# Kernel optimization log

Measured on AMD Instinct MI355X. Metric: run time of the kernel, lower is better.

The kernel has to match this reference:

```python
"""Hybrid bidirectional encoder block: parallel neighbourhood-attention and multi-head-latent-attention
branches on a shared RMS-normalised input, merged by per-channel sigmoid gates (Griffin-style),
followed by a squared-ReLU MLP. Sixteen learned meta tokens are prepended and dropped at the end.

Inputs:
  x            (BATCH, SEQ, D_MODEL)            float32
  meta         (N_META, D_MODEL)
  norm_mix     (DEPTH, D_MODEL)
  w_in         (DEPTH, D_MODEL, D_IN)           single combined input projection
  na_rpb       (DEPTH, NA_HEADS, 2*NA_WIN_H-1, 2*NA_WIN_W-1)
  mla_q_norm   (DEPTH, MLA_Q_RANK)
  w_uq         (DEPTH, MLA_Q_RANK, MLA_HEADS*(MLA_NOPE_DIM+MLA_ROPE_DIM))
  mla_kv_norm  (DEPTH, MLA_KV_RANK)
  w_ukv        (DEPTH, MLA_KV_RANK, MLA_HEADS*(MLA_NOPE_DIM+MLA_V_DIM))
  w_na_out     (DEPTH, NA_W, D_MODEL)
  w_mla_out    (DEPTH, MLA_W, D_MODEL)
  w_out        (DEPTH, D_MODEL, D_MODEL)
  norm_ffn     (DEPTH, D_MODEL)
  w_ff1        (DEPTH, D_MODEL, D_FF)
  w_ff2        (DEPTH, D_FF, D_MODEL)
  norm_final   (D_MODEL,)
Output: (BATCH, SEQ, D_MODEL)
"""
import jax, jax.numpy as jnp
from jax import lax
import numpy as np

D_MODEL = 1024
BATCH = 4
SEQ = 4096
DEPTH = 1

N_META = 16
GRID_W = 64
NA_HEADS = 8
NA_HEAD_DIM = 64
NA_WIN_H = 8
NA_WIN_W = 16
NA_QBLK_W = 16
NA_KBLK_W = 32
NA_W = NA_HEADS * NA_HEAD_DIM
MLA_HEADS = 8
MLA_NOPE_DIM = 64
MLA_ROPE_DIM = 32
MLA_V_DIM = 64
MLA_Q_RANK = 384
MLA_KV_RANK = 256
MLA_QBLK = 128
MLA_W = MLA_HEADS * MLA_V_DIM
ROPE_THETA = 10000.0
D_FF = 4 * D_MODEL
EPS = 1e-6

IN_SIZES = (NA_W, NA_W, NA_W, MLA_Q_RANK, MLA_KV_RANK, MLA_ROPE_DIM, D_MODEL, D_MODEL)
D_IN = sum(IN_SIZES)
IN_SPLITS = tuple(int(s) for s in np.cumsum(IN_SIZES)[:-1])


def rmsnorm(x, g):
    xf = x.astype(jnp.float32)
    y = xf * lax.rsqrt(jnp.mean(xf * xf, axis=-1, keepdims=True) + EPS)
    return (y * g.astype(jnp.float32)).astype(x.dtype)


def rope(x, cos, sin):
    half = x.shape[-1] // 2
    x1, x2 = x[..., :half], x[..., half:]
    return jnp.concatenate([x1 * cos - x2 * sin, x2 * cos + x1 * sin], axis=-1).astype(x.dtype)


def neighborhood_attention(q, k, v, rpb):
    """q,k,v: (B, L, H, dh), L = N_META + n_tok. Grid tokens attend to a clamped
    kh x NA_WIN_W window of grid neighbours plus all meta tokens; meta tokens attend
    to meta tokens. rpb: (H, 2*NA_WIN_H-1, 2*NA_WIN_W-1) bias over the 2-D offset."""
    B, L, H, dh = q.shape
    n_tok = L - N_META
    rows = n_tok // GRID_W
    kh = min(NA_WIN_H, rows)
    scale = dh ** -0.5
    qm, km, vm = q[:, :N_META], k[:, :N_META], v[:, :N_META]
    qg = q[:, N_META:].reshape(B, rows, GRID_W, H, dh)
    kg = k[:, N_META:].reshape(B, rows, GRID_W, H, dh)
    vg = v[:, N_META:].reshape(B, rows, GRID_W, H, dh)

    s_m = jnp.einsum('bqhd,bkhd->bhqk', qm, km, preferred_element_type=jnp.float32) * scale
    p_m = jax.nn.softmax(s_m, axis=-1).astype(vm.dtype)
    out_meta = jnp.einsum('bhqk,bkhd->bqhd', p_m, vm)

    n_cb = GRID_W // NA_QBLK_W
    qcol = np.arange(GRID_W).reshape(n_cb, NA_QBLK_W)
    cstart = np.clip(qcol - NA_WIN_W // 2, 0, GRID_W - NA_WIN_W)
    kb0 = np.clip(np.arange(n_cb) * NA_QBLK_W - NA_WIN_W // 2, 0, GRID_W - NA_KBLK_W)
    kcol = kb0[:, None] + np.arange(NA_KBLK_W)
    kc = kcol[:, None, :]
    cvalid = (kc >= cstart[..., None]) & (kc < cstart[..., None] + NA_WIN_W)
    dc_idx = np.clip(kc - qcol[:, :, None] + NA_WIN_W - 1, 0, 2 * NA_WIN_W - 2)
    bias_c = rpb.astype(jnp.float32)[:, :, dc_idx]
    cvalid_b = jnp.asarray(cvalid)[None, None, :, :, None, :]

    def row_block(r):
        rs = jnp.clip(r - kh // 2, 0, rows - kh)
        k_rows = lax.dynamic_slice_in_dim(kg, rs, kh, axis=1)
        v_rows = lax.dynamic_slice_in_dim(vg, rs, kh, axis=1)
        k_blk = k_rows[:, :, kcol]
        v_blk = v_rows[:, :, kcol]
        q_row = lax.dynamic_index_in_dim(qg, r, axis=1, keepdims=False)
        q_row = q_row.reshape(B, n_cb, NA_QBLK_W, H, dh)
        s_grid = jnp.einsum('bnqhd,banchd->bhnqac', q_row, k_blk,
                            preferred_element_type=jnp.float32) * scale
        dr_idx = rs + jnp.arange(kh) - r + NA_WIN_H - 1
        bias = bias_c[:, dr_idx].transpose(0, 2, 3, 1, 4)
        s_grid = jnp.where(cvalid_b, s_grid + bias[None], -jnp.inf)
        s_grid = s_grid.reshape(B, H, n_cb, NA_QBLK_W, kh * NA_KBLK_W)
        s_meta = jnp.einsum('bnqhd,bmhd->bhnqm', q_row, km,
                            preferred_element_type=jnp.float32) * scale
        p = jax.nn.softmax(jnp.concatenate([s_meta, s_grid], axis=-1), axis=-1).astype(v.dtype)
        p_meta = p[..., :N_META]
        p_grid = p[..., N_META:].reshape(B, H, n_cb, NA_QBLK_W, kh, NA_KBLK_W)
        out = (jnp.einsum('bhnqm,bmhd->bnqhd', p_meta, vm)
               + jnp.einsum('bhnqac,banchd->bnqhd', p_grid, v_blk))
        return out.reshape(B, GRID_W, H, dh)

    out_grid = lax.map(row_block, jnp.arange(rows))
    out_grid = out_grid.transpose(1, 0, 2, 3, 4).reshape(B, n_tok, H, dh)
    return jnp.concatenate([out_meta, out_grid], axis=1)


def mla_attention(c_q, c_kv, k_rope_raw, q_norm, w_uq, kv_norm, w_ukv, cos, sin):
    """Bidirectional multi-head latent attention. c_q: (B,L,MLA_Q_RANK), c_kv: (B,L,MLA_KV_RANK),
    k_rope_raw: (B,L,MLA_ROPE_DIM) shared across heads. Returns (B, L, MLA_W)."""
    B, L, _ = c_q.shape
    H = MLA_HEADS
    q = (rmsnorm(c_q, q_norm) @ w_uq).reshape(B, L, H, MLA_NOPE_DIM + MLA_ROPE_DIM)
    q_nope = q[..., :MLA_NOPE_DIM]
    q_rope = rope(q[..., MLA_NOPE_DIM:], cos[:, None, :], sin[:, None, :])
    kv = (rmsnorm(c_kv, kv_norm) @ w_ukv).reshape(B, L, H, MLA_NOPE_DIM + MLA_V_DIM)
    k_nope, v = kv[..., :MLA_NOPE_DIM], kv[..., MLA_NOPE_DIM:]
    k_rope = rope(k_rope_raw, cos, sin)
    scale = (MLA_NOPE_DIM + MLA_ROPE_DIM) ** -0.5

    def attend(qn, qr):
        s = (jnp.einsum('bqhd,bkhd->bhqk', qn, k_nope, preferred_element_type=jnp.float32)
             + jnp.einsum('bqhr,bkr->bhqk', qr, k_rope, preferred_element_type=jnp.float32)) * scale
        p = jax.nn.softmax(s, axis=-1).astype(v.dtype)
        return jnp.einsum('bhqk,bkhd->bqhd', p, v)

    out_meta = attend(q_nope[:, :N_META], q_rope[:, :N_META])
    n_tok = L - N_META
    n_blk = n_tok // MLA_QBLK
    qn_b = q_nope[:, N_META:].reshape(B, n_blk, MLA_QBLK, H, MLA_NOPE_DIM).swapaxes(0, 1)
    qr_b = q_rope[:, N_META:].reshape(B, n_blk, MLA_QBLK, H, MLA_ROPE_DIM).swapaxes(0, 1)
    out_blk = lax.map(lambda t: attend(t[0], t[1]), (qn_b, qr_b))
    out_blk = out_blk.swapaxes(0, 1).reshape(B, n_tok, H, MLA_V_DIM)
    return jnp.concatenate([out_meta, out_blk], axis=1).reshape(B, L, MLA_W)


def setup_inputs(seed: int = 0) -> dict:
    key = jax.random.key(seed)
    ks = jax.random.split(key, 18)
    f32 = jnp.float32

    def w(k, shape, fan_in):
        return jax.random.normal(k, shape, f32) * (fan_in ** -0.5)

    def gain(k, shape):
        return 1.0 + 0.05 * jax.random.normal(k, shape, f32)

    return {
        "x": jax.random.normal(ks[0], (BATCH, SEQ, D_MODEL), f32),
        "meta": jax.random.normal(ks[1], (N_META, D_MODEL), f32),
        "norm_mix": gain(ks[2], (DEPTH, D_MODEL)),
        "w_in": w(ks[3], (DEPTH, D_MODEL, D_IN), D_MODEL),
        "na_rpb": 0.1 * jax.random.normal(ks[4], (DEPTH, NA_HEADS, 2 * NA_WIN_H - 1, 2 * NA_WIN_W - 1), f32),
        "mla_q_norm": gain(ks[5], (DEPTH, MLA_Q_RANK)),
        "w_uq": w(ks[6], (DEPTH, MLA_Q_RANK, MLA_HEADS * (MLA_NOPE_DIM + MLA_ROPE_DIM)), MLA_Q_RANK),
        "mla_kv_norm": gain(ks[7], (DEPTH, MLA_KV_RANK)),
        "w_ukv": w(ks[8], (DEPTH, MLA_KV_RANK, MLA_HEADS * (MLA_NOPE_DIM + MLA_V_DIM)), MLA_KV_RANK),
        "w_na_out": w(ks[9], (DEPTH, NA_W, D_MODEL), NA_W),
        "w_mla_out": w(ks[10], (DEPTH, MLA_W, D_MODEL), MLA_W),
        "w_out": w(ks[11], (DEPTH, D_MODEL, D_MODEL), D_MODEL),
        "norm_ffn": gain(ks[12], (DEPTH, D_MODEL)),
        "w_ff1": w(ks[13], (DEPTH, D_MODEL, D_FF), D_MODEL),
        "w_ff2": w(ks[14], (DEPTH, D_FF, D_MODEL), D_FF),
        "norm_final": gain(ks[15], (D_MODEL,)),
    }


def reference(x, meta, norm_mix, w_in, na_rpb, mla_q_norm, w_uq, mla_kv_norm, w_ukv,
              w_na_out, w_mla_out, w_out, norm_ffn, w_ff1, w_ff2, norm_final):
    B, S, D = x.shape
    h = jnp.concatenate([jnp.broadcast_to(meta.astype(x.dtype)[None], (B, N_META, D)), x], axis=1)
    L = S + N_META
    pos = jnp.arange(L, dtype=jnp.float32)
    inv_freq = 1.0 / (ROPE_THETA ** (jnp.arange(0, MLA_ROPE_DIM, 2, dtype=jnp.float32) / MLA_ROPE_DIM))
    ang = pos[:, None] * inv_freq[None, :]
    cos, sin = jnp.cos(ang).astype(x.dtype), jnp.sin(ang).astype(x.dtype)

    for l in range(DEPTH):
        hn = rmsnorm(h, norm_mix[l])
        proj = hn @ w_in[l]
        q_na, k_na, v_na, c_q, c_kv, k_rope_raw, g_na, g_mla = jnp.split(proj, IN_SPLITS, axis=-1)
        o_na = neighborhood_attention(
            q_na.reshape(B, L, NA_HEADS, NA_HEAD_DIM),
            k_na.reshape(B, L, NA_HEADS, NA_HEAD_DIM),
            v_na.reshape(B, L, NA_HEADS, NA_HEAD_DIM),
            na_rpb[l]).reshape(B, L, NA_W) @ w_na_out[l]
        o_mla = mla_attention(c_q, c_kv, k_rope_raw, mla_q_norm[l], w_uq[l],
                              mla_kv_norm[l], w_ukv[l], cos, sin) @ w_mla_out[l]
        merged = jax.nn.sigmoid(g_na) * o_na + jax.nn.sigmoid(g_mla) * o_mla
        h = h + merged @ w_out[l]
        fn = rmsnorm(h, norm_ffn[l])
        h = h + jnp.square(jax.nn.relu(fn @ w_ff1[l])) @ w_ff2[l]

    return rmsnorm(h, norm_final)[:, N_META:]
```

## Files before the change

kernel.hip:

```cpp
#include <hip/hip_runtime.h>
#include <hip/hip_cooperative_groups.h>
#include <cstdio>
#include <cstdint>
constexpr int NWAVES = 8;
constexpr int BATCH = 4, SEQ = 4096, DM = 1024, NMETA = 16, M = BATCH * SEQ, KPB = 4224  , LTOT = 4112;
constexpr int D_IN = 4256, N_IN = 4352, FF = 4096;
constexpr float EPS = 1e-6f;
constexpr size_t MiB = 1u << 20;
constexpr size_t WS_ROPE = 0, WS_MP = 786432;
constexpr size_t WS_WIN = 1 * MiB, WS_WUQ = 9 * MiB + 512 * 1024, WS_WUKV = 10 * MiB + 256 * 1024, WS_WNA = 11 * MiB, WS_WMLA = 12 * MiB, WS_WOUT = 13 * MiB, WS_WFF1 = 15 * MiB, WS_WFF2 = 23 * MiB;
constexpr size_t WS_SSQ_CKV = 31 * MiB;
constexpr size_t WS_HN = 32 * MiB, WS_MG = 32 * MiB;
constexpr size_t WS_QNA = 64 * MiB, WS_H2B = 64 * MiB, WS_KNA = 80 * MiB, WS_VNA = 96 * MiB + 512 * 1024, WS_QM = 113 * MiB, WS_KM = 137 * MiB, WS_VM = 162 * MiB;
constexpr size_t WS_GNA = 179 * MiB, WS_GMLA = 211 * MiB, WS_SSQ_CQ = 243 * MiB, WS_SSQ_H2 = 244 * MiB, WS_SSQ_H3 = 245 * MiB, WS_END = 256 * MiB;
constexpr size_t WS_U = 97 * MiB;
constexpr size_t DO_CQ = 0, DO_CKV = 12 * MiB, DO_T = 0, DO_ONA = 32 * MiB, DO_OMLA = 48 * MiB;
static_assert(WS_WIN + (size_t)N_IN * DM * 2 <= WS_WUQ && WS_WUQ + 768 * 384 * 2 <= WS_WUKV && WS_WUKV + 1024 * 256 * 2 <= WS_WNA && WS_WFF2 + (size_t)DM * FF * 2 <= WS_SSQ_CKV, "weights map");
static_assert(WS_SSQ_CKV + (size_t)M * 8 * 4 <= WS_HN && WS_KNA + (size_t)BATCH * KPB * 512 * 2 <= WS_VNA && WS_VNA + (size_t)BATCH * KPB * 512 * 2 <= WS_QM && WS_QM + (size_t)M * 768 * 2 <= WS_KM, "map 1");
static_assert(WS_KM + (size_t)BATCH * KPB * 768 * 2 <= WS_VM && WS_VM + (size_t)BATCH * KPB * 512 * 2 <= WS_GNA && WS_GMLA + (size_t)M * DM * 2 <= WS_SSQ_CQ && WS_SSQ_H3 + (size_t)M * 64 <= WS_END, "map 2");
static_assert(WS_U + (size_t)M * FF * 2 <= WS_SSQ_CQ && WS_H2B + (size_t)M * DM * 2 <= WS_U && WS_MP + 16 * 1312 * 4 <= WS_WIN && (size_t)LTOT * 32 * 4 <= WS_MP && DO_CKV + (size_t)M * 256 * 2 <= DO_ONA, "map 3");
namespace pg8 {
#define PG8_LAS __attribute__((address_space(3)))
typedef unsigned short bf16_t;
typedef short bf16x8 __attribute__((ext_vector_type(8)));
typedef float f32x4 __attribute__((ext_vector_type(4)));
typedef unsigned u32x4 __attribute__((ext_vector_type(4)));
constexpr int BM = 256, BK = 64, HALF = 128, HTB = HALF * BK * 2  , STAGE_BYTES = 8 * HTB, NXCD = 8, WGM = 8;

__host__ __device__ __forceinline__ int lds_byte(int r, int c) { const int st = (r >> 4) * 2 + (c >> 5), rr = r & 15, cc = c & 31, ob = rr * 64 + cc * 2; return st * 1024 + (ob ^ (((ob >> 9) & 1) << 5)); }
__host__ __device__ __forceinline__ void stage_rc(int b, int& R, int& C) { const int st = b / 1024, sb = b % 1024, swz = sb ^ (((sb >> 9) & 1) << 5); R = (st >> 1) * 16 + swz / 64; C = (st & 1) * 32 + (swz % 64) / 2; }
__host__ __device__ __forceinline__ int perm32(int rho) { const int n = rho >> 4, i = rho & 15; return 8 * (i >> 2) + 4 * n + (i & 3); }

struct Unit { int pm, pn, g; };
struct Gemm { const bf16_t* A; const bf16_t* Bt; const bf16_t* A1; const bf16_t* Bt1; int M, N, K; };

struct StaticOrder {
    int nM, nN, nwg, G, c;
    __host__ __device__ void init(int M, int N, int G_, int c_) { nM = M / BM; nN = N / BM; nwg = nM * nN; G = G_; c = c_; }
    __host__ __device__ bool next(int i, Unit& u) const {
        const long L = (long)i * G + c; if (L >= nwg) return false;
        int wgid = (int)L; { const int q = nwg / NXCD, r = nwg % NXCD, xcd = wgid % NXCD, off = wgid / NXCD; wgid = (xcd < r ? xcd * (q + 1) : r * (q + 1) + (xcd - r) * q) + off; }
        const int nig = WGM * nN, gid = wgid / nig, fm = gid * WGM, gsz = (nM - fm) < WGM ? (nM - fm) : WGM;
        u.pm = fm + ((wgid % nig) % gsz); u.pn = (wgid % nig) / gsz; u.g = 0; return true;
    }
    __device__ __forceinline__ void a_ready(const Unit&) const {}
    __device__ __forceinline__ void done(const Unit&) const {}
};

typedef float f32x2 __attribute__((ext_vector_type(2)));
typedef __bf16 bf16x2_cv __attribute__((ext_vector_type(2)));
__device__ __forceinline__ unsigned cvt_pk_bf16(float lo, float hi) { const f32x2 v = {lo, hi}; const bf16x2_cv b = __builtin_convertvector(v, bf16x2_cv); return __builtin_bit_cast(unsigned, b); }
__device__ __forceinline__ u32x4 pack8(const f32x4 a, const f32x4 b) { u32x4 w; w.x = cvt_pk_bf16(a[0], a[1]); w.y = cvt_pk_bf16(a[2], a[3]); w.z = cvt_pk_bf16(b[0], b[1]); w.w = cvt_pk_bf16(b[2], b[3]); return w; }
__device__ __forceinline__ void unpack8(const u32x4 w, f32x4& a, f32x4& b) {
    a[0] = __uint_as_float(w.x << 16); a[1] = __uint_as_float(w.x & 0xffff0000u); a[2] = __uint_as_float(w.y << 16); a[3] = __uint_as_float(w.y & 0xffff0000u);
    b[0] = __uint_as_float(w.z << 16); b[1] = __uint_as_float(w.z & 0xffff0000u); b[2] = __uint_as_float(w.w << 16); b[3] = __uint_as_float(w.w & 0xffff0000u); }
__device__ __forceinline__ float sigm(float x) { return __builtin_amdgcn_rcpf(1.f + __builtin_amdgcn_exp2f(-1.4426950408889634f * x)); }
__device__ __forceinline__ f32x4 sigm4(const f32x4 v) { f32x4 r; r[0] = sigm(v[0]); r[1] = sigm(v[1]); r[2] = sigm(v[2]); r[3] = sigm(v[3]); return r; }
__device__ __forceinline__ float sq4(const f32x4 v) { return (v[0] * v[0] + v[1] * v[1]) + (v[2] * v[2] + v[3] * v[3]); }
__device__ __forceinline__ float red_fq(float s) { s += __shfl_xor(s, 16); s += __shfl_xor(s, 32); return s; }
__device__ __forceinline__ int keyrow(int m) { return (m >> 12) * 4224 + 16 + (m & 4095); }
constexpr float RMS_EPS = 1e-6f;
__device__ __forceinline__ u32x4 rope8(const f32x4 x1, const f32x4 x2, const float* rope, int pos, int fq) {
    const f32x4* t = (const f32x4*)(rope + ((size_t)pos * 16 + 4 * fq) * 2); const f32x4 t0 = t[0], t1 = t[1];
    f32x4 o1, o2;
    o1[0] = x1[0] * t0[0] - x2[0] * t0[1]; o2[0] = x2[0] * t0[0] + x1[0] * t0[1];
    o1[1] = x1[1] * t0[2] - x2[1] * t0[3]; o2[1] = x2[1] * t0[2] + x1[1] * t0[3];
    o1[2] = x1[2] * t1[0] - x2[2] * t1[1]; o2[2] = x2[2] * t1[0] + x1[2] * t1[1];
    o1[3] = x1[3] * t1[2] - x2[3] * t1[3]; o2[3] = x2[3] * t1[2] + x1[3] * t1[3];
    return pack8(o1, o2);
}
#define EPI_ROWS _Pragma("unroll") for (int ai = 0; ai < 2; ++ai) _Pragma("unroll") for (int m = 0; m < 4; ++m)

struct EpiP1 {
    static constexpr bool PERM = true, AFTER_DRAIN = false;
    unsigned char* ws; bf16_t *CKV, *CQ, *KM; float *ssq_ckv, *ssq_cq; const float* rope;
    __device__ __forceinline__ void operator()(const f32x4 (&acc)[2][2][4][2], const Unit& u, int wr, int wc, int fr, int fq) const {
        { int t_ = threadIdx.x; asm volatile("" : "+v"(t_)); fr = t_ & 15; fq = (t_ >> 4) & 3; }
        const int row0 = u.pm * BM + wr * 64 + fr;
#pragma unroll
        for (int bj = 0; bj < 2; ++bj) {
            const int ct = u.pn * 2 + bj, cw = wc * 32 + 8 * fq;
            if (ct < 12) {
                const int which = ct >> 2; bf16_t* base = (bf16_t*)(ws + (which == 0 ? WS_QNA : (which == 1 ? WS_KNA : WS_VNA))); const int col = (ct & 3) * 128 + cw;
                EPI_ROWS { const int row = row0 + ai * HALF + m * 16; const int orow = which == 0 ? row : keyrow(row);
                    *(u32x4*)(base + (size_t)orow * 512 + col) = pack8(acc[ai][bj][m][0], acc[ai][bj][m][1]); }
            } else if (ct < 14) {
                const int col = (ct - 12) * 128 + cw, slot = (ct - 12) * 4 + wc;
                EPI_ROWS { const int row = row0 + ai * HALF + m * 16;
                    *(u32x4*)(CKV + (size_t)row * 256 + col) = pack8(acc[ai][bj][m][0], acc[ai][bj][m][1]);
                    const float s = red_fq(sq4(acc[ai][bj][m][0]) + sq4(acc[ai][bj][m][1])); if (fq == 0) ssq_ckv[(size_t)row * 8 + slot] = s; }
            } else if (ct < 30) {
                bf16_t* base = (bf16_t*)(ws + (ct < 22 ? WS_GNA : WS_GMLA)); const int col = ((ct - 14) & 7) * 128 + cw;
                EPI_ROWS { const int row = row0 + ai * HALF + m * 16;
                    *(u32x4*)(base + (size_t)row * 1024 + col) = pack8(sigm4(acc[ai][bj][m][0]), sigm4(acc[ai][bj][m][1])); }
            } else if (ct < 33) {
                const int col = (ct - 30) * 128 + cw, slot = (ct - 30) * 4 + wc;
                EPI_ROWS { const int row = row0 + ai * HALF + m * 16;
                    *(u32x4*)(CQ + (size_t)row * 384 + col) = pack8(acc[ai][bj][m][0], acc[ai][bj][m][1]);
                    const float s = red_fq(sq4(acc[ai][bj][m][0]) + sq4(acc[ai][bj][m][1])); if (fq == 0) ssq_cq[(size_t)row * 16 + slot] = s; }
            } else if (wc == 0) {
                EPI_ROWS { const int row = row0 + ai * HALF + m * 16; const int pos = 16 + (row & 4095);
                    const u32x4 w = rope8(acc[ai][bj][m][0], acc[ai][bj][m][1], rope, pos, fq);
                    bf16_t* kp = KM + (size_t)keyrow(row) * 768 + 64 + 8 * fq;
#pragma unroll
                    for (int h = 0; h < 8; ++h) *(u32x4*)(kp + h * 96) = w; }
            }
        }
    }
};
struct EpiP2Q {
    static constexpr bool PERM = true, AFTER_DRAIN = false;
    bf16_t* QM; const float* ssq_cq; const float* rope;
    __device__ __forceinline__ void operator()(const f32x4 (&acc)[2][2][4][2], const Unit& u, int wr, int wc, int fr, int fq) const {
        { int t_ = threadIdx.x; asm volatile("" : "+v"(t_)); fr = t_ & 15; fq = (t_ >> 4) & 3; }
        const int row0 = u.pm * BM + wr * 64 + fr;
        EPI_ROWS { const int row = row0 + ai * HALF + m * 16;
            const f32x4* sp = (const f32x4*)(ssq_cq + (size_t)row * 16); const f32x4 s0 = sp[0], s1 = sp[1], s2 = sp[2];
            const float ss = ((s0[0] + s0[1]) + (s0[2] + s0[3])) + ((s1[0] + s1[1]) + (s1[2] + s1[3])) + ((s2[0] + s2[1]) + (s2[2] + s2[3]));
            const float rstd = 1.0f / sqrtf(ss * (1.0f / 384.0f) + RMS_EPS);
#pragma unroll
            for (int bj = 0; bj < 2; ++bj) {
                const f32x4 v0 = acc[ai][bj][m][0] * rstd, v1 = acc[ai][bj][m][1] * rstd;
// ... 344 lines not shown
  for (int j = 1; j + 1 < NT; j += 2) {
    SBAR(); qkt<DQK>(pB0, pB1, K_lds + 16384, qr, r32, hi);
    finishSM(pA0, pA1, alA, l_reg, pa0, pa1, pa2, pa3); SBAR();
    SLOAD(SO, j + 2); SBAR();
    pv2(o, vb0, pa0, pa1, pa2, pa3); MASK(pB0, pB1, j); partialSM<DQK>(pB0, pB1, m_reg, mnB, alB);
    __syncthreads(); SWAIT(); SWRITE(0, SE);
    RESC(alB); __syncthreads();
    SBAR(); qkt<DQK>(pA0, pA1, K_lds, qr, r32, hi);
    finishSM(pB0, pB1, alB, l_reg, pa0, pa1, pa2, pa3); SBAR();
    if (j + 3 < NT) SLOAD(SE, j + 3); SBAR();
    pv2(o, vb0 + 16384, pa0, pa1, pa2, pa3); MASK(pA0, pA1, j + 1); partialSM<DQK>(pA0, pA1, m_reg, mnA, alA);
    __syncthreads(); SWAIT(); SWRITE(1, SO);
    RESC(alA); __syncthreads();
  }
  SBAR(); qkt<DQK>(pB0, pB1, K_lds + 16384, qr, r32, hi);
  finishSM(pA0, pA1, alA, l_reg, pa0, pa1, pa2, pa3); SBAR();
  pv2(o, vb0, pa0, pa1, pa2, pa3); MASK(pB0, pB1, NT - 1); partialSM<DQK>(pB0, pB1, m_reg, mnB, alB);
  __syncthreads(); RESC(alB);
  finishSM(pB0, pB1, alB, l_reg, pa0, pa1, pa2, pa3); SBAR();
  pv2(o, vb0 + 16384, pa0, pa1, pa2, pa3);
  if (hi == 0) li_l[r32] = l_reg; asm volatile("s_waitcnt lgkmcnt(0)" ::: "memory");
  float rli[16];
#pragma unroll
  for (int r = 0; r < 16; ++r) rli[r] = __builtin_amdgcn_rcpf(li_l[crow(r, hi)]);
  bf16_t* Ow = Ob + (size_t)(wid * 32) * LDO;
#pragma unroll
  for (int r = 0; r < 16; ++r) { const int orow = crow(r, hi);
#pragma unroll
    for (int d0 = 0; d0 < 2; ++d0) Ow[(size_t)orow * LDO + d0 * 32 + r32] = (bf16_t)(cvtpk(o[d0][r] * rli[r], 0.f) & 0xffffu); }
  __syncthreads();
#undef KEYBASE
#undef SLOAD
#undef SWRITE
#undef SWAIT
#undef RESC
#undef MASK
}
#undef KSWZ
#undef SBAR
}
namespace cg = cooperative_groups;
#define LAS __attribute__((address_space(3)))
typedef unsigned short bf16;
typedef unsigned v4u __attribute__((ext_vector_type(4)));
typedef float f32x4 __attribute__((ext_vector_type(4)));
__device__ __forceinline__ unsigned f2bf(float f) { unsigned u = __builtin_bit_cast(unsigned, f); return (u + 0x7fffu + ((u >> 16) & 1u)) >> 16; }
__device__ __forceinline__ unsigned pk2(float lo, float hi) { return f2bf(lo) | (f2bf(hi) << 16); }
__device__ __forceinline__ float wave_sum(float v) {
#pragma unroll
    for (int o = 1; o < 64; o <<= 1) v += __shfl_xor(v, o);
    return v;
}
#define LDS_WAIT() asm volatile("s_waitcnt lgkmcnt(0)" ::: "memory")
__device__ __forceinline__ int pperm(int d) { return d < 16 ? 8 * (d >> 2) + (d & 3) : 8 * ((d - 16) >> 2) + 4 + (d & 3); }
__device__ __forceinline__ int dstcol(int mat, int n) {
    if (mat == 0) { if (n < 1536) return n; if (n < 1920) return n - 1536 + 3840; if (n < 2176) return n - 1920 + 1536; if (n < 2208) return 4224 + pperm(n - 2176); if (n < 3232) return n - 2208 + 1792; return n - 3232 + 2816; }
    if (mat == 1) { const int h = n / 96, j = n % 96; return j < 64 ? h * 64 + j : 512 + h * 32 + pperm(j - 64); }
    if (mat == 2) { const int h = n >> 7, j = n & 127; return j < 64 ? h * 64 + j : 512 + h * 64 + (j - 64); }
    return n;
}
__device__ __forceinline__ void p0_transpose_item(const float* W, int K, int N, bf16* WT, const float* gain, int mat, LAS float* scr, int item, int lane) {
    const int nblk = N / 32, kb = item / nblk, nb = item % nblk, k0 = 64 * kb, n0 = 32 * nb;
#pragma unroll 8
    for (int i = 0; i < 32; ++i) { const int kk = 2 * i + (lane >> 5); const float g = gain ? gain[k0 + kk] : 1.f; scr[kk * 33 + (lane & 31)] = W[(size_t)(k0 + kk) * N + n0 + (lane & 31)] * g; }
    LDS_WAIT(); asm volatile("" ::: "memory");
    const int c = lane & 7;
#pragma unroll
    for (int j = 0; j < 4; ++j) { const int n = (lane >> 3) + 8 * j; const LAS float* s = scr + (8 * c) * 33 + n;
        v4u o; o.x = pk2(s[0 * 33], s[1 * 33]); o.y = pk2(s[2 * 33], s[3 * 33]); o.z = pk2(s[4 * 33], s[5 * 33]); o.w = pk2(s[6 * 33], s[7 * 33]);
        *(v4u*)(WT + (size_t)dstcol(mat, n0 + n) * K + k0 + 8 * c) = o; }
    LDS_WAIT(); asm volatile("" ::: "memory");
}
__device__ __forceinline__ void rms_row_to_bf16(const float* xrow, bf16* orow, int lane) {
    const f32x4* xr = (const f32x4*)xrow + lane;
    f32x4 v[4]; float s = 0.f;
#pragma unroll
    for (int j = 0; j < 4; ++j) { v[j] = xr[64 * j]; s += (v[j].x * v[j].x + v[j].y * v[j].y) + (v[j].z * v[j].z + v[j].w * v[j].w); }
    const float rstd = 1.f / sqrtf(wave_sum(s) * (1.f / DM) + EPS);
    unsigned long long* o8 = (unsigned long long*)orow + lane;
#pragma unroll
    for (int j = 0; j < 4; ++j) o8[64 * j] = (unsigned long long)pk2(v[j].x * rstd, v[j].y * rstd) | ((unsigned long long)pk2(v[j].z * rstd, v[j].w * rstd) << 32);
}

struct Args { const float* in[16]; float* out; unsigned char* ws; };

__device__ __forceinline__ void meta_part1(const float* meta, const float* norm_mix, const float* w_in, float* MP, LAS float* L, int ci, int tid) {
    const int wave = tid >> 6, lane = tid & 63;
    for (int j = wave; j < 16; j += 8) {
        float x[16]; float s = 0.f;
#pragma unroll
        for (int i = 0; i < 16; ++i) { x[i] = meta[j * 1024 + lane + 64 * i]; s += x[i] * x[i]; }
        const float rstd = 1.f / sqrtf(wave_sum(s) * (1.f / 1024.f) + EPS);
#pragma unroll
        for (int i = 0; i < 16; ++i) L[j * 1024 + lane + 64 * i] = x[i] * rstd * norm_mix[lane + 64 * i];
    }
    __syncthreads();
    const int n0 = ci < 32 ? 512 + 32 * ci : 1920 + 32 * (ci - 32);
    const int col = lane & 31, part = wave * 2 + (lane >> 5), kb = part * 64;
    float acc[16];
#pragma unroll
    for (int j = 0; j < 16; ++j) acc[j] = 0.f;
    for (int k = kb; k < kb + 64; k += 4) {
        const float w0 = w_in[(size_t)k * D_IN + n0 + col], w1 = w_in[(size_t)(k + 1) * D_IN + n0 + col], w2 = w_in[(size_t)(k + 2) * D_IN + n0 + col], w3 = w_in[(size_t)(k + 3) * D_IN + n0 + col];
#pragma unroll
        for (int j = 0; j < 16; ++j) { const f32x4 h = *(const LAS f32x4*)(L + j * 1024 + k); acc[j] += (h.x * w0 + h.y * w1) + (h.z * w2 + h.w * w3); }
    }
#pragma unroll
    for (int j = 0; j < 16; ++j) L[16384 + (part * 16 + j) * 32 + col] = acc[j];
    __syncthreads();
    { const int j = tid >> 5, c = tid & 31; float s = 0.f;
#pragma unroll
      for (int p = 0; p < 16; ++p) s += L[16384 + (p * 16 + j) * 32 + c];
      MP[j * 1312 + 32 * ci + c] = s; }
    __syncthreads();
}
__device__ __forceinline__ void meta_part2(const float* MP, const float* kvn, const float* w_ukv, const float* rope, bf16* KNA, bf16* VNA, bf16* KM, bf16* VM, LAS float* L, int tid) {
    const int wave = tid >> 6, lane = tid & 63;
    for (int idx = tid; idx < 16 * 1024; idx += 512) { const int j = idx >> 10, c = idx & 1023; const bf16 v = (bf16)f2bf(MP[j * 1312 + c]); bf16* dst = c < 512 ? KNA : VNA;
#pragma unroll
        for (int b = 0; b < BATCH; ++b) dst[(size_t)(b * KPB + j) * 512 + (c & 511)] = v; }
    for (int j = wave; j < 16; j += 8) {
        float x[4]; float s = 0.f;
#pragma unroll
        for (int i = 0; i < 4; ++i) { x[i] = MP[j * 1312 + 1024 + lane + 64 * i]; s += x[i] * x[i]; }
        const float rstd = 1.f / sqrtf(wave_sum(s) * (1.f / 256.f) + EPS);
#pragma unroll
        for (int i = 0; i < 4; ++i) L[j * 256 + lane + 64 * i] = x[i] * rstd * kvn[lane + 64 * i];
    }
    __syncthreads();
    for (int q = 0; q < 4; ++q) {
        const int n0 = (wave * 4 + q) * 32, col = lane & 31, half = lane >> 5;
        float acc[16];
#pragma unroll
        for (int j = 0; j < 16; ++j) acc[j] = 0.f;
        for (int k = half * 128; k < half * 128 + 128; k += 4) {
            const float w0 = w_ukv[(size_t)k * 1024 + n0 + col], w1 = w_ukv[(size_t)(k + 1) * 1024 + n0 + col], w2 = w_ukv[(size_t)(k + 2) * 1024 + n0 + col], w3 = w_ukv[(size_t)(k + 3) * 1024 + n0 + col];
#pragma unroll
            for (int j = 0; j < 16; ++j) { const f32x4 h = *(const LAS f32x4*)(L + j * 256 + k); acc[j] += (h.x * w0 + h.y * w1) + (h.z * w2 + h.w * w3); }
        }
#pragma unroll
        for (int j = 0; j < 16; ++j) acc[j] += __shfl_xor(acc[j], 32);
        if (half == 0) { const int n = n0 + col, h = n >> 7, jj = n & 127;
#pragma unroll
            for (int j = 0; j < 16; ++j) { const bf16 v = (bf16)f2bf(acc[j]);
#pragma unroll
                for (int b = 0; b < BATCH; ++b) { if (jj < 64) KM[(size_t)(b * KPB + j) * 768 + h * 96 + jj] = v; else VM[(size_t)(b * KPB + j) * 512 + h * 64 + (jj - 64)] = v; } } }
    }
    if (tid < 256) { const int j = tid >> 4, i = tid & 15; const float x1 = MP[j * 1312 + 1280 + i], x2 = MP[j * 1312 + 1296 + i], c = rope[(j * 16 + i) * 2], s = rope[(j * 16 + i) * 2 + 1];
        const bf16 o1 = (bf16)f2bf(x1 * c - x2 * s), o2 = (bf16)f2bf(x2 * c + x1 * s); const int p1 = pperm(i), p2 = pperm(16 + i);
        for (int b = 0; b < BATCH; ++b) for (int h = 0; h < 8; ++h) { KM[(size_t)(b * KPB + j) * 768 + h * 96 + 64 + p1] = o1; KM[(size_t)(b * KPB + j) * 768 + h * 96 + 64 + p2] = o2; } }
    __syncthreads();
}


#define GRID_SYNC() do { asm volatile("s_waitcnt vmcnt(0)" ::: "memory"); grid.sync(); \
    if (wave == 0) { __builtin_amdgcn_fence(__ATOMIC_ACQUIRE, "agent"); asm volatile("s_waitcnt vmcnt(0)" ::: "memory"); } __syncthreads(); } while (0)
__global__ void __launch_bounds__(NWAVES * 64, 2) mega_fwd(Args a) {
    extern __shared__ __attribute__((aligned(16))) unsigned char lds[];
    cg::grid_group grid = cg::this_grid();
    LAS unsigned char* L3 = (LAS unsigned char*)lds;
    const int tid = threadIdx.x, lane = tid & 63, wave = __builtin_amdgcn_readfirstlane(tid >> 6);
    const int G = gridDim.x, bx = blockIdx.x; const int vcu = (G % 8 == 0) ? (bx % 8) * (G / 8) + bx / 8 : bx;
    unsigned char* ws = a.ws;
    const float *x = a.in[0], *meta = a.in[1], *norm_mix = a.in[2], *w_in = a.in[3], *na_rpb = a.in[4], *q_norm = a.in[5], *w_uq = a.in[6], *kv_norm = a.in[7], *w_ukv = a.in[8],
                *w_na_out = a.in[9], *w_mla_out = a.in[10], *w_out = a.in[11], *norm_ffn = a.in[12], *w_ff1 = a.in[13], *w_ff2 = a.in[14], *norm_final = a.in[15];
    float* out = a.out;
    float* ROPE = (float*)(ws + WS_ROPE); float* MP = (float*)(ws + WS_MP);
    bf16 *Win_t = (bf16*)(ws + WS_WIN), *Wuq_t = (bf16*)(ws + WS_WUQ), *Wukv_t = (bf16*)(ws + WS_WUKV), *Wna_t = (bf16*)(ws + WS_WNA), *Wmla_t = (bf16*)(ws + WS_WMLA), *Wout_t = (bf16*)(ws + WS_WOUT),
         *Wff1_t = (bf16*)(ws + WS_WFF1), *Wff2_t = (bf16*)(ws + WS_WFF2);
    bf16 *HN = (bf16*)(ws + WS_HN), *QM = (bf16*)(ws + WS_QM), *MG = (bf16*)(ws + WS_MG), *QNA = (bf16*)(ws + WS_QNA), *H2B = (bf16*)(ws + WS_H2B), *KNA = (bf16*)(ws + WS_KNA), *VNA = (bf16*)(ws + WS_VNA),
         *CQ = (bf16*)((unsigned char*)a.out + DO_CQ), *CKV = (bf16*)((unsigned char*)a.out + DO_CKV), *ONA = (bf16*)((unsigned char*)a.out + DO_ONA), *TB = (bf16*)((unsigned char*)a.out + DO_T), *KM = (bf16*)(ws + WS_KM), *VM = (bf16*)(ws + WS_VM), *GNA = (bf16*)(ws + WS_GNA), *GMLA = (bf16*)(ws + WS_GMLA), *OMLA = (bf16*)((unsigned char*)a.out + DO_OMLA), *U = (bf16*)(ws + WS_U);
    float *SSQ_CKV = (float*)(ws + WS_SSQ_CKV), *SSQ_CQ = (float*)(ws + WS_SSQ_CQ), *SSQ_H2 = (float*)(ws + WS_SSQ_H2), *SSQ_H3 = (float*)(ws + WS_SSQ_H3);

#ifndef NO_P0
    {
        for (int ci = bx; ci < 41; ci += G) meta_part1(meta, norm_mix, w_in, MP, (LAS float*)L3, ci, tid);
        LAS float* scr = (LAS float*)(L3 + wave * 16384);
        const int gw = vcu * NWAVES + wave, NGW = G * NWAVES;
        constexpr int I_IN = (DM / 64) * (D_IN / 32), I_UQ = (384 / 64) * (768 / 32), I_UKV = (256 / 64) * (1024 / 32), I_NA = (512 / 64) * (1024 / 32), I_OUT = (DM / 64) * (DM / 32),
                      I_F1 = (DM / 64) * (FF / 32), I_F2 = (FF / 64) * (DM / 32), NITEMS = I_IN + I_UQ + I_UKV + 2 * I_NA + I_OUT + I_F1 + I_F2;
        for (int it = gw; it < NITEMS; it += NGW) {
            int r = it;
            if (r < I_IN) { p0_transpose_item(w_in, DM, D_IN, Win_t, norm_mix, 0, scr, r, lane); continue; } r -= I_IN;
            if (r < I_UQ) { p0_transpose_item(w_uq, 384, 768, Wuq_t, q_norm, 1, scr, r, lane); continue; } r -= I_UQ;
            if (r < I_UKV) { p0_transpose_item(w_ukv, 256, 1024, Wukv_t, kv_norm, 2, scr, r, lane); continue; } r -= I_UKV;
            if (r < I_NA) { p0_transpose_item(w_na_out, 512, 1024, Wna_t, nullptr, 3, scr, r, lane); continue; } r -= I_NA;
            if (r < I_NA) { p0_transpose_item(w_mla_out, 512, 1024, Wmla_t, nullptr, 3, scr, r, lane); continue; } r -= I_NA;
            if (r < I_OUT) { p0_transpose_item(w_out, DM, DM, Wout_t, nullptr, 3, scr, r, lane); continue; } r -= I_OUT;
            if (r < I_F1) { p0_transpose_item(w_ff1, DM, FF, Wff1_t, norm_ffn, 3, scr, r, lane); continue; } r -= I_F1;
            p0_transpose_item(w_ff2, FF, DM, Wff2_t, nullptr, 3, scr, r, lane);
        }
        for (int m = gw; m < M; m += NGW) rms_row_to_bf16(x + (size_t)m * DM, HN + (size_t)m * DM, lane);
        const int gt = bx * (NWAVES * 64) + tid, NGT = G * NWAVES * 64;
        for (int e = gt; e < LTOT * 16; e += NGT) {
            const int pos = e >> 4, i = e & 15;
            const float inv = __builtin_amdgcn_exp2f(-(float)i * (13.287712379549449f / 16.0f));
            const float ang = (float)pos * inv;
            double rev = (double)ang * 0.15915494309189535; rev -= __builtin_rint(rev);
            const float rv = (float)rev;
            ROPE[2 * e] = __builtin_amdgcn_cosf(rv); ROPE[2 * e + 1] = __builtin_amdgcn_sinf(rv);
        }
        const v4u z = {0u, 0u, 0u, 0u};
        for (int e = gt; e < 96 * 128; e += NGT) *(v4u*)(Win_t + (size_t)D_IN * DM + (size_t)e * 8) = z;
        for (int e = gt; e < BATCH * 112 * 288; e += NGT) {
            const int c = e % 288, rr = e / 288, b = rr / 112, kr = LTOT + rr % 112; const size_t row = (size_t)b * KPB + kr;
            if (c < 64) *(v4u*)(KNA + row * 512 + c * 8) = z; else if (c < 128) *(v4u*)(VNA + row * 512 + (c - 64) * 8) = z;
            else if (c < 224) *(v4u*)(KM + row * 768 + (c - 128) * 8) = z; else *(v4u*)(VM + row * 512 + (c - 224) * 8) = z;
        }
    }
#endif
    GRID_SYNC();
#ifndef NO_P1
    {
        if (bx == G - 1) meta_part2(MP, kv_norm, w_ukv, ROPE, KNA, VNA, KM, VM, (LAS float*)L3, tid);
        pg8::Gemm g{HN, Win_t, nullptr, nullptr, M, N_IN, DM}; pg8::StaticOrder S; S.init(M, N_IN, G, bx);
        pg8::EpiP1 E{ws, CKV, CQ, KM, SSQ_CKV, SSQ_CQ, ROPE};
        pg8::gemm_phase<pg8::EpiP1, pg8::StaticOrder, true, true>(L3, g, S, E);
    }
#endif
    GRID_SYNC();
#ifndef NO_P2
    {
#ifndef NO_P2A
        { pg8::Gemm g{CQ, Wuq_t, nullptr, nullptr, M, 768, 384}; pg8::StaticOrder S; S.init(M, 768, G, bx);
          pg8::EpiP2Q E{QM, SSQ_CQ, ROPE};
          pg8::gemm_phase<pg8::EpiP2Q, pg8::StaticOrder, false, true>(L3, g, S, E); }
#endif
        __syncthreads();
#ifndef NO_P2B
        { pg8::Gemm g{CKV, Wukv_t, nullptr, nullptr, M, 1024, 256}; pg8::StaticOrder S; S.init(M, 1024, G, bx);
          pg8::EpiP2KV E{KM, VM, SSQ_CKV};
          pg8::gemm_phase<pg8::EpiP2KV, pg8::StaticOrder, false, true>(L3, g, S, E); }
#endif
    }
#endif
    GRID_SYNC();
#ifndef NO_P3
    {
        for (int u = vcu; u < 1024; u += G) {
            if (u < 512) { const int bh = u >> 4, qb = u & 15, b = bh >> 3, h = bh & 7;
                att::attn_unit<96, false>(QM + (size_t)(b * SEQ + 256 * qb) * 768 + h * 96, KM + (size_t)b * KPB * 768 + h * 96, VM + (size_t)b * KPB * 512 + h * 64,
                                          OMLA + (size_t)(b * SEQ + 256 * qb) * 512 + h * 64, 66, 0, 0, 0, nullptr, (char*)lds);
            } else { const int v = u - 512, bh = v >> 4, rg = v & 15, b = bh >> 3, h = bh & 7, r0 = 4 * rg;
                const int krow0 = min(max(r0 - 4, 0), 56), klast = min(max(r0 + 3 - 4, 0), 56) + 7, nkr = klast - krow0 + 1; const int NT = (1 + nkr + 1) & ~1;
                att::attn_unit<64, true>(QNA + (size_t)(b * SEQ + 256 * rg) * 512 + h * 64, KNA + (size_t)b * KPB * 512 + h * 64, VNA + (size_t)b * KPB * 512 + h * 64,
                                         ONA + (size_t)(b * SEQ + 256 * rg) * 512 + h * 64, NT, r0, krow0, nkr, na_rpb + h * 15 * 31, (char*)lds);
            }
        }
    }
#endif
    GRID_SYNC();
#ifndef NO_P4
    {
        pg8::Gemm g{ONA, Wna_t, nullptr, nullptr, M, DM, 512}; pg8::StaticOrder S; S.init(M, DM, G, bx);
        pg8::EpiP4 E{ws, TB, MG, 0};
        pg8::gemm_phase<pg8::EpiP4, pg8::StaticOrder, false, true>(L3, g, S, E);
    }
    GRID_SYNC();
    {
        pg8::Gemm g{OMLA, Wmla_t, nullptr, nullptr, M, DM, 512}; pg8::StaticOrder S; S.init(M, DM, G, bx);
        pg8::EpiP4 E{ws, TB, MG, 1};
        pg8::gemm_phase<pg8::EpiP4, pg8::StaticOrder, false, true>(L3, g, S, E);
    }
#endif
    GRID_SYNC();
#ifndef NO_P5
    {
        pg8::Gemm g{MG, Wout_t, nullptr, nullptr, M, DM, DM}; pg8::StaticOrder S; S.init(M, DM, G, bx);
        pg8::EpiP5 E{x, out, H2B, SSQ_H2};
        pg8::gemm_phase<pg8::EpiP5, pg8::StaticOrder, false, true>(L3, g, S, E);
    }
#endif
    GRID_SYNC();
#ifndef NO_P6
    {
        pg8::Gemm g{H2B, Wff1_t, nullptr, nullptr, M, FF, DM}; pg8::StaticOrder S; S.init(M, FF, G, bx);
        pg8::EpiP6 E{U, SSQ_H2};
        pg8::gemm_phase<pg8::EpiP6, pg8::StaticOrder, true, true>(L3, g, S, E);
    }
#endif
    GRID_SYNC();
#ifndef NO_P7
    {
        pg8::Gemm g{U, Wff2_t, nullptr, nullptr, M, DM, FF}; pg8::StaticOrder S; S.init(M, DM, G, bx);
        pg8::EpiP7 E{out, SSQ_H3};
        pg8::gemm_phase<pg8::EpiP7, pg8::StaticOrder, false, true>(L3, g, S, E);
    }
#endif
    GRID_SYNC();
#ifndef NO_P8
    {
        pg8::StaticOrder S; S.init(M, DM, G, bx); pg8::Unit u;
        for (int i = 0; S.next(i, u); ++i) {
            const f32x4 gn = *((const f32x4*)(norm_final + u.pn * 256) + lane);
            for (int r = 0; r < 32; ++r) { const int row = u.pm * 256 + wave * 32 + r;
                const float rstd = 1.f / sqrtf(pg8::sum16(SSQ_H3 + (size_t)row * 16) * (1.f / DM) + EPS);
                f32x4* rp = (f32x4*)(out + (size_t)row * DM + u.pn * 256) + lane; *rp = *rp * rstd * gn; }
        }
    }
#endif
}

constexpr int LDS_BYTES = 131072 + 2048;
extern "C" void kernel_launch(void* const* d_in, const int* in_sizes, int n_in, void* d_out, int out_size, void* d_ws, size_t ws_size, hipStream_t stream) {
    static int grid = 0;
    if (grid == 0) {
        if (n_in != 16 || out_size != M * DM || ws_size < WS_END) { fprintf(stderr, "kernel_launch: unexpected shapes (n_in %d out %d ws %zu)\n", n_in, out_size, ws_size); grid = -1; return; }
        int dev = 0, cus = 0, per_cu = 0;
        hipGetDevice(&dev); hipDeviceGetAttribute(&cus, hipDeviceAttributeMultiprocessorCount, dev);
        hipFuncSetAttribute((const void*)mega_fwd, hipFuncAttributeMaxDynamicSharedMemorySize, LDS_BYTES);
        if (hipOccupancyMaxActiveBlocksPerMultiprocessor(&per_cu, (const void*)mega_fwd, NWAVES * 64, LDS_BYTES) != hipSuccess || per_cu < 1) { fprintf(stderr, "kernel_launch: occupancy query failed (%d)\n", per_cu); (void)hipGetLastError(); per_cu = 1; }
        grid = cus;
    }
    if (grid < 0) return;
    Args a{};
    for (int i = 0; i < 16; ++i) a.in[i] = (const float*)d_in[i];
    a.out = (float*)d_out; a.ws = (unsigned char*)d_ws;
    void* args[] = {&a};
    hipError_t e = hipLaunchCooperativeKernel((const void*)mega_fwd, dim3(grid), dim3(NWAVES * 64), args, LDS_BYTES, stream);
    if (e != hipSuccess) fprintf(stderr, "kernel_launch: cooperative launch failed: %s (grid %d)\n", hipGetErrorString(e), grid);
}
```

Before: 1.303 ms.

## Replace cooperative grid syncs with hierarchical per-XCD atomic barrier

Swaps most cooperative-groups grid.sync calls between phases for a custom two-level barrier. Blocks first count arrivals on a per-XCD counter, and one leader per XCD then synchronises on a top-level counter. Each barrier uses relaxed atomics with sleep-spin and a timeout escape. The aim is to cut barrier latency and cross-die atomic traffic across the roughly eight phase boundaries, in exchange for a memset per launch and the risk of incorrect synchronisation if the timeout fires or the arrival counts are inconsistent.

```diff
diff --git a/kernel.hip b/kernel.hip
--- a/kernel.hip
+++ b/kernel.hip
@@ -7,7 +7,7 @@
 constexpr int D_IN = 4256, N_IN = 4352, FF = 4096;
 constexpr float EPS = 1e-6f;
 constexpr size_t MiB = 1u << 20;
-constexpr size_t WS_ROPE = 0, WS_MP = 786432;
+constexpr size_t WS_ROPE = 0, WS_MP = 786432, WS_BAR = 917504  ;
 constexpr size_t WS_WIN = 1 * MiB, WS_WUQ = 9 * MiB + 512 * 1024, WS_WUKV = 10 * MiB + 256 * 1024, WS_WNA = 11 * MiB, WS_WMLA = 12 * MiB, WS_WOUT = 13 * MiB, WS_WFF1 = 15 * MiB, WS_WFF2 = 23 * MiB;
 constexpr size_t WS_SSQ_CKV = 31 * MiB;
 constexpr size_t WS_HN = 32 * MiB, WS_MG = 32 * MiB;
@@ -36,8 +36,8 @@
 
 struct StaticOrder {
     int nM, nN, nwg, G, c;
-    __host__ __device__ void init(int M, int N, int G_, int c_) { nM = M / BM; nN = N / BM; nwg = nM * nN; G = G_; c = c_; }
-    __host__ __device__ bool next(int i, Unit& u) const {
+    __host__ __device__ __forceinline__ void init(int M, int N, int G_, int c_) { nM = M / BM; nN = N / BM; nwg = nM * nN; G = G_; c = c_; }
+    __host__ __device__ __forceinline__ bool next(int i, Unit& u) const {
         const long L = (long)i * G + c; if (L >= nwg) return false;
         int wgid = (int)L; { const int q = nwg / NXCD, r = nwg % NXCD, xcd = wgid % NXCD, off = wgid / NXCD; wgid = (xcd < r ? xcd * (q + 1) : r * (q + 1) + (xcd - r) * q) + off; }
         const int nig = WGM * nN, gid = wgid / nig, fm = gid * WGM, gsz = (nM - fm) < WGM ? (nM - fm) : WGM;
@@ -548,6 +548,74 @@
     for (int j = 0; j < 4; ++j) o8[64 * j] = (unsigned long long)pk2(v[j].x * rstd, v[j].y * rstd) | ((unsigned long long)pk2(v[j].z * rstd, v[j].w * rstd) << 32);
 }
 
+#define XB_TMO      128
+#define XB_XCNT(j)  (256  + 64 * (j))
+#define XB_XSUB(j)  (1280 + 64 * (j))
+#define XB_XGEN(j)  (2304 + 64 * (j))
+#define XB_TOP      3328
+#define XB_TOPGEN   3392
+#define XCD_BAR_WORDS 3456
+#define XB_SPIN_CAP (1u << 18)
+
+__device__ __forceinline__ unsigned xb_ld(unsigned* p)              { return __hip_atomic_load(p, __ATOMIC_RELAXED, __HIP_MEMORY_SCOPE_AGENT); }
+__device__ __forceinline__ unsigned xb_add(unsigned* p, unsigned v) { return __hip_atomic_fetch_add(p, v, __ATOMIC_RELAXED, __HIP_MEMORY_SCOPE_AGENT); }
+__device__ __forceinline__ unsigned xb_xcc_id() { return (unsigned)__builtin_amdgcn_s_getreg((3 << 11) | 20) & 0xFu; }
+#define XB_SPIN(cond, bar) do { unsigned _sp = 0; while (cond) { __builtin_amdgcn_s_sleep(1); \
+    if ((++_sp & 255u) == 0u) { if (xb_ld(&(bar)[XB_TMO])) break; if (_sp > XB_SPIN_CAP) { atomicAdd(&(bar)[XB_TMO], 1u); break; } } } } while (0)
+
+struct XcdBarrier {
+    unsigned* bar; unsigned x;
+    volatile LAS unsigned* st;
+};
+
+__device__ __forceinline__ XcdBarrier xcd_barrier_post(unsigned* bar, volatile LAS unsigned* st) {
+    XcdBarrier b; b.bar = bar; b.x = xb_xcc_id(); b.st = st;
+    if (threadIdx.x == 0) (void)xb_add(&bar[XB_XCNT(b.x)], 1u);
+    return b;
+}
+__device__ __forceinline__ void xcd_barrier_complete(unsigned* bar, unsigned x, unsigned& nloc, unsigned& nx) {
+    const unsigned G = gridDim.x * gridDim.y * gridDim.z;
+    unsigned sum, cnt, mine, sp = 0u;
+    for (;;) {
+        sum = 0u; cnt = 0u; mine = 0u;
+#pragma unroll
+        for (unsigned j = 0; j < 16; ++j) { const unsigned c = xb_ld(&bar[XB_XCNT(j)]); sum += c; cnt += (c > 0u) ? 1u : 0u; mine = (j == x) ? c : mine; }
+        if (sum == G) break;
+        __builtin_amdgcn_s_sleep(1);
+        if ((++sp & 255u) == 0u) { if (xb_ld(&bar[XB_TMO])) break; if (sp > XB_SPIN_CAP) { atomicAdd(&bar[XB_TMO], 1u); break; } }
+    }
+    nloc = mine > 0u ? mine : 1u; nx = cnt > 0u ? cnt : 1u;
+}
+
+__device__ __forceinline__ void xcd_barrier(const XcdBarrier& b) {
+    asm volatile("s_waitcnt vmcnt(0)" ::: "memory");
+    __syncthreads();
+    if (threadIdx.x == 0) {
+        unsigned* bar = b.bar;
+        __builtin_amdgcn_s_waitcnt(0);
+        unsigned nloc = b.st[0], nx = b.st[1];
+        if (nloc == 0u) { xcd_barrier_complete(bar, b.x, nloc, nx); b.st[0] = nloc; b.st[1] = nx; }
+        const unsigned old = xb_add(&bar[XB_XSUB(b.x)], 1u);
+        const unsigned gen = old / nloc;
+        if (old + 1u == (gen + 1u) * nloc) {
+            __builtin_amdgcn_fence(__ATOMIC_RELEASE, "agent");
+            asm volatile("s_waitcnt vmcnt(0)" ::: "memory");
+            const unsigned og = xb_add(&bar[XB_TOP], 1u);
+            const unsigned tg = og / nx;
+            if (og + 1u == (tg + 1u) * nx) xb_add(&bar[XB_TOPGEN], 1u);
+            else XB_SPIN(xb_ld(&bar[XB_TOPGEN]) == tg, bar);
+            __builtin_amdgcn_fence(__ATOMIC_ACQUIRE, "agent");
+            xb_add(&bar[XB_XGEN(b.x)], 1u);
+            asm volatile("s_waitcnt vmcnt(0)" ::: "memory");
+        } else {
+            XB_SPIN(xb_ld(&bar[XB_XGEN(b.x)]) == gen, bar);
+            __builtin_amdgcn_fence(__ATOMIC_ACQUIRE, "agent");
+            asm volatile("s_waitcnt vmcnt(0)" ::: "memory");
+        }
+    }
+    __syncthreads();
+}
+
 struct Args { const float* in[16]; float* out; unsigned char* ws; };
 
 __device__ __forceinline__ void meta_part1(const float* meta, const float* norm_mix, const float* w_in, float* MP, LAS float* L, int ci, int tid) {
@@ -621,6 +689,7 @@
 
 #define GRID_SYNC() do { asm volatile("s_waitcnt vmcnt(0)" ::: "memory"); grid.sync(); \
     if (wave == 0) { __builtin_amdgcn_fence(__ATOMIC_ACQUIRE, "agent"); asm volatile("s_waitcnt vmcnt(0)" ::: "memory"); } __syncthreads(); } while (0)
+#define XCD_SYNC() xcd_barrier(xbar)
 __global__ void __launch_bounds__(NWAVES * 64, 2) mega_fwd(Args a) {
     extern __shared__ __attribute__((aligned(16))) unsigned char lds[];
     cg::grid_group grid = cg::this_grid();
@@ -628,6 +697,9 @@
     const int tid = threadIdx.x, lane = tid & 63, wave = __builtin_amdgcn_readfirstlane(tid >> 6);
     const int G = gridDim.x, bx = blockIdx.x; const int vcu = (G % 8 == 0) ? (bx % 8) * (G / 8) + bx / 8 : bx;
     unsigned char* ws = a.ws;
+    if (tid < 16) ((LAS unsigned*)(L3 + 131072 + 64))[tid] = 0u;
+    __syncthreads();
+    const XcdBarrier xbar = xcd_barrier_post((unsigned*)(ws + WS_BAR), (volatile LAS unsigned*)(L3 + 131072 + 64));
     const float *x = a.in[0], *meta = a.in[1], *norm_mix = a.in[2], *w_in = a.in[3], *na_rpb = a.in[4], *q_norm = a.in[5], *w_uq = a.in[6], *kv_norm = a.in[7], *w_ukv = a.in[8],
                 *w_na_out = a.in[9], *w_mla_out = a.in[10], *w_out = a.in[11], *norm_ffn = a.in[12], *w_ff1 = a.in[13], *w_ff2 = a.in[14], *norm_final = a.in[15];
     float* out = a.out;
@@ -684,7 +756,7 @@
         pg8::gemm_phase<pg8::EpiP1, pg8::StaticOrder, true, true>(L3, g, S, E);
     }
 #endif
-    GRID_SYNC();
+    XCD_SYNC();
 #ifndef NO_P2
     {
 #ifndef NO_P2A
@@ -700,7 +772,7 @@
 #endif
     }
 #endif
-    GRID_SYNC();
+    XCD_SYNC();
 #ifndef NO_P3
     {
         for (int u = vcu; u < 1024; u += G) {
@@ -715,21 +787,21 @@
         }
     }
 #endif
-    GRID_SYNC();
+    XCD_SYNC();
 #ifndef NO_P4
     {
         pg8::Gemm g{ONA, Wna_t, nullptr, nullptr, M, DM, 512}; pg8::StaticOrder S; S.init(M, DM, G, bx);
         pg8::EpiP4 E{ws, TB, MG, 0};
         pg8::gemm_phase<pg8::EpiP4, pg8::StaticOrder, false, true>(L3, g, S, E);
     }
-    GRID_SYNC();
+    XCD_SYNC();
     {
         pg8::Gemm g{OMLA, Wmla_t, nullptr, nullptr, M, DM, 512}; pg8::StaticOrder S; S.init(M, DM, G, bx);
         pg8::EpiP4 E{ws, TB, MG, 1};
         pg8::gemm_phase<pg8::EpiP4, pg8::StaticOrder, false, true>(L3, g, S, E);
     }
 #endif
-    GRID_SYNC();
+    XCD_SYNC();
 #ifndef NO_P5
     {
         pg8::Gemm g{MG, Wout_t, nullptr, nullptr, M, DM, DM}; pg8::StaticOrder S; S.init(M, DM, G, bx);
@@ -737,7 +809,7 @@
         pg8::gemm_phase<pg8::EpiP5, pg8::StaticOrder, false, true>(L3, g, S, E);
     }
 #endif
-    GRID_SYNC();
+    XCD_SYNC();
 #ifndef NO_P6
     {
         pg8::Gemm g{H2B, Wff1_t, nullptr, nullptr, M, FF, DM}; pg8::StaticOrder S; S.init(M, FF, G, bx);
@@ -745,7 +817,7 @@
         pg8::gemm_phase<pg8::EpiP6, pg8::StaticOrder, true, true>(L3, g, S, E);
     }
 #endif
-    GRID_SYNC();
+    XCD_SYNC();
 #ifndef NO_P7
     {
         pg8::Gemm g{U, Wff2_t, nullptr, nullptr, M, DM, FF}; pg8::StaticOrder S; S.init(M, DM, G, bx);
@@ -753,7 +825,7 @@
         pg8::gemm_phase<pg8::EpiP7, pg8::StaticOrder, false, true>(L3, g, S, E);
     }
 #endif
-    GRID_SYNC();
+    XCD_SYNC();
 #ifndef NO_P8
     {
         pg8::StaticOrder S; S.init(M, DM, G, bx); pg8::Unit u;
@@ -779,6 +851,7 @@
         grid = cus;
     }
     if (grid < 0) return;
+    if (hipMemsetAsync((char*)d_ws + WS_BAR, 0, 16384, stream) != hipSuccess) { fprintf(stderr, "kernel_launch: memset of the barrier words failed\n"); return; }
     Args a{};
     for (int i = 0; i < 16; ++i) a.in[i] = (const float*)d_in[i];
     a.out = (float*)d_out; a.ws = (unsigned char*)d_ws;
```

Result: faster. 1.112 ms (-14.6%).
